# Kernel tuning notes

Measured on AMD Instinct MI355X. Metric: run time of the kernel, lower is better.

## Reference

```python
"""Hybrid interleaved decoder trunk: 4 post-norm (DeepNorm) layers alternating RWKV-7 time mixing (layers 0, 2) and causal differential attention with a shared T5 relative-position bias (layers 1, 3). Every layer is followed by a gated MLP with a causal depthwise conv (width 3) on the gate branch.
Input  x: (BATCH, SEQ, D_MODEL) float32.
Output   : (BATCH, SEQ, D_MODEL) float32.
"""
import math
import jax, jax.numpy as jnp
from jax import lax

D_MODEL = 2048
BATCH = 2
SEQ = 8192
DEPTH = 4

N_MIXERS = 2
N_RWKV = (DEPTH + 1) // 2
N_DIFF = DEPTH // 2
RWKV_HEAD = 64
RWKV_HEADS = D_MODEL // RWKV_HEAD
LORA_DECAY = 96
LORA_AAA = 96
LORA_MV = 64
LORA_GATE = 128
GN_EPS = 64e-5
DIFF_QK = 128
DIFF_V = 256
DIFF_HEADS = D_MODEL // DIFF_V
Q_BLOCK = 128
REL_BUCKETS = 32
REL_MAX_EXACT = 16
REL_MAX_DIST = 128
D_FF = ((8 * D_MODEL // 3 + 127) // 128) * 128
CONV_W = 3
LN_EPS = 1e-5
ALPHA = (2 * DEPTH) ** 0.25
BETA = (8 * DEPTH) ** -0.25


def layer_norm(x, g, b):
    xf = x.astype(jnp.float32)
    mu = xf.mean(-1, keepdims=True)
    var = jnp.square(xf - mu).mean(-1, keepdims=True)
    return ((xf - mu) * lax.rsqrt(var + LN_EPS) * g + b).astype(x.dtype)


def token_shift(x):
    return jnp.pad(x, ((0, 0), (1, 0), (0, 0)))[:, :-1]


def wkv7_scan(r, decay, k, v, a_vec, b_vec):
    """RWKV-7 state recurrence. All inputs (B, T, H, N). State S: (B, H, N_v, N_k).
    S_t = S_{t-1} (diag(w_t) + a_t^T b_t) + v_t^T k_t ;  y_t = S_t r_t."""
    B, T, H, N = r.shape

    def step(S, inp):
        r_t, w_t, k_t, v_t, a_t, b_t = inp
        sa = jnp.einsum('bhij,bhj->bhi', S, a_t)
        S = S * w_t[:, :, None, :] + sa[..., None] * b_t[:, :, None, :] + v_t[..., None] * k_t[:, :, None, :]
        y = jnp.einsum('bhij,bhj->bhi', S, r_t)
        return S, y

    xs = tuple(jnp.moveaxis(t.astype(jnp.float32), 1, 0) for t in (r, decay, k, v, a_vec, b_vec))
    S0 = jnp.zeros((B, H, N, N), jnp.float32)
    _, y = lax.scan(step, S0, xs)
    return jnp.moveaxis(y, 0, 1)


def rwkv7_mix(x, v_first, vres, mu, w_rkv, w0, w1, w2, a0, a1, a2, g1, g2, k_k, k_a, r_k, lnx_g, lnx_b, w_o):
    B, T, D = x.shape
    H, N = RWKV_HEADS, RWKV_HEAD
    xx = token_shift(x) - x
    xr, xw, xk, xv, xa, xg = (x + xx * mu[i] for i in range(6))
    r = xr @ w_rkv[0]
    k = xk @ w_rkv[1]
    v = xv @ w_rkv[2]
    w = -jax.nn.softplus(-(w0 + jnp.tanh(xw @ w1) @ w2)) - 0.5
    if vres is None:
        v_first = v
    else:
        v0, v1, v2 = vres
        v = v + (v_first - v) * jax.nn.sigmoid(v0 + (xv @ v1) @ v2)
    a = jax.nn.sigmoid(a0 + (xa @ a1) @ a2)
    g = jax.nn.sigmoid(xg @ g1) @ g2
    kk = (k * k_k).reshape(B, T, H, N).astype(jnp.float32)
    kk = kk / jnp.maximum(jnp.sqrt(jnp.sum(kk * kk, -1, keepdims=True)), 1e-12)
    k = k * (1 + (a - 1) * k_a)
    r_h = r.reshape(B, T, H, N)
    k_h = k.reshape(B, T, H, N)
    v_h = v.reshape(B, T, H, N)
    a_h = a.reshape(B, T, H, N).astype(jnp.float32)
    decay = jnp.exp(-jnp.exp(w.astype(jnp.float32))).reshape(B, T, H, N)
    y = wkv7_scan(r_h, decay, k_h, v_h, -kk, kk * a_h)
    mean = y.mean(-1, keepdims=True)
    var = jnp.square(y - mean).mean(-1, keepdims=True)
    y = ((y - mean) * lax.rsqrt(var + GN_EPS)).reshape(B, T, D) * lnx_g + lnx_b
    bonus = jnp.sum(r_h * k_h * r_k, -1, keepdims=True) * v_h
    y = (y + bonus.reshape(B, T, D)).astype(x.dtype)
    return (y * g) @ w_o, v_first


def rel_bucket(dist):
    n = jnp.maximum(dist, 0)
    large = REL_MAX_EXACT + (jnp.log(jnp.maximum(n, 1).astype(jnp.float32) / REL_MAX_EXACT)
                             / math.log(REL_MAX_DIST / REL_MAX_EXACT)
                             * (REL_BUCKETS - REL_MAX_EXACT)).astype(jnp.int32)
    large = jnp.minimum(large, REL_BUCKETS - 1)
    return jnp.where(n < REL_MAX_EXACT, n, large)


def diff_attn_mix(x, w_qkv, lam, subln_g, w_o, rel_bias, lambda_init):
    B, T, D = x.shape
    H = DIFF_HEADS
    q, k, v = jnp.split(x @ w_qkv, 3, axis=-1)
    q = q.reshape(B, T, H, 2, DIFF_QK) * (DIFF_QK ** -0.5)
    k = k.reshape(B, T, H, 2, DIFF_QK)
    v = v.reshape(B, T, H, DIFF_V)
    lamf = lam.astype(jnp.float32)
    lam_full = jnp.exp(jnp.sum(lamf[0] * lamf[1])) - jnp.exp(jnp.sum(lamf[2] * lamf[3])) + lambda_init
    k_pos = jnp.arange(T)
    n_blk = T // Q_BLOCK

    def block(i):
        start = i * Q_BLOCK
        q_blk = lax.dynamic_slice_in_dim(q, start, Q_BLOCK, axis=1)
        s = jnp.einsum('bqhcd,bkhcd->bhcqk', q_blk, k).astype(jnp.float32)
        dist = (start + jnp.arange(Q_BLOCK))[:, None] - k_pos[None, :]
        bias = jnp.transpose(rel_bias[rel_bucket(dist)], (2, 0, 1))
        s = s + bias[None, :, None].astype(jnp.float32)
        s = jnp.where(dist >= 0, s, -1e30)
        p = jax.nn.softmax(s, axis=-1)
        attn = p[:, :, 0] - lam_full * p[:, :, 1]
        return jnp.einsum('bhqk,bkhd->bqhd', attn.astype(v.dtype), v)

    o = lax.map(block, jnp.arange(n_blk))
    o = jnp.moveaxis(o, 0, 1).reshape(B, T, H, DIFF_V).astype(jnp.float32)
    o = o * lax.rsqrt(jnp.mean(o * o, -1, keepdims=True) + LN_EPS) * subln_g * (1.0 - lambda_init)
    return o.reshape(B, T, D).astype(x.dtype) @ w_o


def conv_glu(x, w_up, conv_w, conv_b, w_down):
    T = x.shape[1]
    u, g = jnp.split(x @ w_up, 2, axis=-1)
    gp = jnp.pad(g, ((0, 0), (CONV_W - 1, 0), (0, 0)))
    gc = conv_b
    for j in range(CONV_W):
        gc = gc + gp[:, j:j + T] * conv_w[j]
    return (u * jax.nn.gelu(gc)) @ w_down


def setup_inputs(seed: int = 0) -> dict:
    key = jax.random.key(seed)
    ks = iter(jax.random.split(key, 40))
    nrm = lambda shape, s: jax.random.normal(next(ks), shape, jnp.float32) * s
    D, H, N, F = D_MODEL, RWKV_HEADS, RWKV_HEAD, D_FF
    nv = max(N_RWKV - 1, 1)
    ramp = (jnp.arange(D, dtype=jnp.float32) / (D - 1)) ** 0.85
    return {
        "x": nrm((BATCH, SEQ, D), 1.0),
        "ln_g": 1.0 + nrm((DEPTH, 2, D), 0.05),
        "ln_b": nrm((DEPTH, 2, D), 0.02),
        "rw_mu": jax.random.uniform(next(ks), (N_RWKV, 6, D), jnp.float32),
        "rw_w_rkv": nrm((N_RWKV, 3, D, D), D ** -0.5),
        "rw_w0": -6.0 + 5.0 * ramp[None] + nrm((N_RWKV, D), 0.1),
        "rw_w1": nrm((N_RWKV, D, LORA_DECAY), D ** -0.5),
        "rw_w2": nrm((N_RWKV, LORA_DECAY, D), 0.1 * LORA_DECAY ** -0.5),
        "rw_a0": nrm((N_RWKV, D), 0.1),
        "rw_a1": nrm((N_RWKV, D, LORA_AAA), D ** -0.5),
        "rw_a2": nrm((N_RWKV, LORA_AAA, D), 0.3 * LORA_AAA ** -0.5),
        "rw_v0": nrm((nv, D), 0.1),
        "rw_v1": nrm((nv, D, LORA_MV), D ** -0.5),
        "rw_v2": nrm((nv, LORA_MV, D), 0.3 * LORA_MV ** -0.5),
        "rw_g1": nrm((N_RWKV, D, LORA_GATE), D ** -0.5),
        "rw_g2": nrm((N_RWKV, LORA_GATE, D), LORA_GATE ** -0.5),
        "rw_k_k": 0.85 + nrm((N_RWKV, D), 0.05),
        "rw_k_a": 1.0 + nrm((N_RWKV, D), 0.05),
        "rw_r_k": nrm((N_RWKV, H, N), 0.1),
        "rw_lnx_g": 1.0 + nrm((N_RWKV, D), 0.05),
        "rw_lnx_b": nrm((N_RWKV, D), 0.02),
        "rw_w_o": nrm((N_RWKV, D, D), BETA * D ** -0.5),
        "da_w_qkv": nrm((N_DIFF, D, 3 * D), D ** -0.5),
        "da_lam": nrm((N_DIFF, 4, DIFF_QK), 0.1),
        "da_subln_g": 1.0 + nrm((N_DIFF, DIFF_V), 0.05),
        "da_w_o": nrm((N_DIFF, D, D), BETA * D ** -0.5),
        "rel_bias": nrm((REL_BUCKETS, DIFF_HEADS), 0.5),
        "ff_w_up": nrm((DEPTH, D, 2 * F), D ** -0.5),
        "ff_conv_w": nrm((DEPTH, CONV_W, F), CONV_W ** -0.5),
        "ff_conv_b": nrm((DEPTH, F), 0.02),
        "ff_w_down": nrm((DEPTH, F, D), BETA * F ** -0.5),
    }


def reference(x, ln_g, ln_b, rw_mu, rw_w_rkv, rw_w0, rw_w1, rw_w2, rw_a0, rw_a1, rw_a2,
              rw_v0, rw_v1, rw_v2, rw_g1, rw_g2, rw_k_k, rw_k_a, rw_r_k, rw_lnx_g, rw_lnx_b, rw_w_o,
              da_w_qkv, da_lam, da_subln_g, da_w_o, rel_bias,
              ff_w_up, ff_conv_w, ff_conv_b, ff_w_down):
    v_first = None
    for i in range(DEPTH):
        j = i // N_MIXERS
        if i % N_MIXERS == 0:
            vres = None if j == 0 else (rw_v0[j - 1], rw_v1[j - 1], rw_v2[j - 1])
            h, v_first = rwkv7_mix(x, v_first, vres, rw_mu[j], rw_w_rkv[j], rw_w0[j], rw_w1[j], rw_w2[j],
                                   rw_a0[j], rw_a1[j], rw_a2[j], rw_g1[j], rw_g2[j], rw_k_k[j], rw_k_a[j],
                                   rw_r_k[j], rw_lnx_g[j], rw_lnx_b[j], rw_w_o[j])
        else:
            lambda_init = 0.8 - 0.6 * math.exp(-0.3 * i)
            h = diff_attn_mix(x, da_w_qkv[j], da_lam[j], da_subln_g[j], da_w_o[j], rel_bias, lambda_init)
        x = layer_norm(ALPHA * x + h, ln_g[i, 0], ln_b[i, 0])
        x = layer_norm(ALPHA * x + conv_glu(x, ff_w_up[i], ff_conv_w[i], ff_conv_b[i], ff_w_down[i]),
                       ln_g[i, 1], ln_b[i, 1])
    return x
```

## Files before the change

kernel.hip:

```cpp
#include <hip/hip_runtime.h>
#include <hip/hip_cooperative_groups.h>
#include <cstdio>
namespace cg = cooperative_groups;

#define LAS __attribute__((address_space(3)))
#define GAS __attribute__((address_space(1)))
typedef _Float16 h16;
typedef _Float16 h16x8 __attribute__((ext_vector_type(8)));
typedef _Float16 h16x4 __attribute__((ext_vector_type(4)));
typedef float f32x4 __attribute__((ext_vector_type(4)));
typedef float f32x2 __attribute__((ext_vector_type(2)));
typedef float f32x16 __attribute__((ext_vector_type(16)));
typedef unsigned u32x4 __attribute__((ext_vector_type(4)));

constexpr int MTOK = 16384, DM = 2048, SEQ = 8192, FF = 5504, LDC1 = 7168;
constexpr float ALPHA = 1.681792830507429f;
constexpr float LOG2E = 1.4426950408889634f;
constexpr float QSCALE = 0.08838834764831845f * LOG2E;
constexpr int LDS_BYTES = 157696;
#define PROBE_MASK 0x0000

constexpr size_t W_B1 = 0, W_B2 = 29360128, W_WO = 33554432, W_UP = 41943040, W_DN = 87031808;
constexpr size_t WS_W16 = 0, WS_X = 117440512, WS_PRE = WS_X + 134217728, WS_XH = WS_PRE + 134217728, WS_VF = WS_XH + 67108864,
                 WS_R1 = WS_VF + 67108864, WS_R2 = WS_R1 + 402653184, WS_Y = WS_R2 + 234881024, WS_BAR = WS_Y + 134217728, WS_END = WS_BAR + 16384;
constexpr size_t R1_DEC = 0, R1_A = 134217728, R1_G = R1_A + 67108864, R1_AA = R1_G + 67108864, R1_YG = R1_AA + 67108864;

struct Params {
    const float* in[31];
    float* out;
    unsigned char* ws;
    int ph_lo, ph_hi;
};

__device__ __forceinline__ int otid() { int t = (int)threadIdx.x; asm volatile("" : "+v"(t)); return t; }
__device__ __forceinline__ int obid() { int t = (int)blockIdx.x; asm volatile("" : "+s"(t)); return t; }
__device__ __forceinline__ float wave_sum(float x) {
#pragma unroll
    for (int o = 32; o >= 1; o >>= 1) x += __shfl_xor(x, o);
    return x;
}
__device__ __forceinline__ float grp16_sum(float x) {
#pragma unroll
    for (int o = 8; o >= 1; o >>= 1) x += __shfl_xor(x, o);
    return x;
}
template <int CTRL> __device__ __forceinline__ float dpp_f(float x) { return __int_as_float(__builtin_amdgcn_update_dpp(0, __float_as_int(x), CTRL, 0xF, 0xF, true)); }
__device__ __forceinline__ float row16_sum(float x) { x += dpp_f<0xB1>(x); x += dpp_f<0x4E>(x); x += dpp_f<0x141>(x); x += dpp_f<0x140>(x); return x; }
__device__ __forceinline__ float sigmoidf_(float x) { return 1.0f / (1.0f + __expf(-x)); }

namespace pg8 {
constexpr int BM = 256, BK = 64, HALF = 128, HTB = HALF * BK * 2, NXCD = 8, WGM = 4;
__device__ __forceinline__ int lds_byte(int r, int c) { const int st = (r >> 4) * 2 + (c >> 5), rr = r & 15, cc = c & 31, ob = rr * 64 + cc * 2; return st * 1024 + (ob ^ (((ob >> 9) & 1) << 5)); }
__device__ __forceinline__ void stage_rc(int b, int& R, int& C) { const int st = b / 1024, sb = b % 1024, swz = sb ^ (((sb >> 9) & 1) << 5); R = (st >> 1) * 16 + swz / 64; C = (st & 1) * 32 + (swz % 64) / 2; }
__device__ __forceinline__ int perm32(int rho) { const int n = rho >> 4, i = rho & 15; return 8 * (i >> 2) + 4 * n + (i & 3); }
struct Unit { int pm, pn; };
struct Order {
    int nM, nN, nwg, G, c;
    __device__ void init(int M, int N, int G_, int c_) { nM = M / BM; nN = N / BM; nwg = nM * nN; G = G_; c = c_; }
    __device__ bool next(int i, Unit& u) const {
        const long L = (long)i * G + c; if (L >= nwg) return false;
        int wgid = (int)L; { const int q = nwg / NXCD, r = nwg % NXCD, xcd = wgid % NXCD, off = wgid / NXCD; wgid = (xcd < r ? xcd * (q + 1) : r * (q + 1) + (xcd - r) * q) + off; }
        const int nig = WGM * nN, gid = wgid / nig, fm = gid * WGM, gsz = (nM - fm) < WGM ? (nM - fm) : WGM;
        u.pm = fm + ((wgid % nig) % gsz); u.pn = (wgid % nig) / gsz; return true;
    }
};

template <class Epi, class AMap>
__device__ __forceinline__ void gemm_phase(LAS unsigned char* lds, const AMap am, const int lda, const h16* Bt, const int ldb, const int M, const int N, const int K, const Epi& E) {
    const int tid = otid(), wid = __builtin_amdgcn_readfirstlane(tid >> 6), lane = tid & 63, wr = wid >> 2, wc = wid & 3, fr = lane & 15, fq = lane >> 4;
    const int nt = K / BK;
    Order S; S.init(M, N, (int)gridDim.x, obid());
    unsigned voffA[2], voffB[2];
#pragma unroll
    for (int i = 0; i < 2; ++i) { int R, C; stage_rc(tid * 16 + i * 8192, R, C); const int Rb = Epi::PERM ? ((R & ~31) + perm32(R & 31)) : R;
        voffA[i] = (unsigned)(R * lda + C) * 2u; voffB[i] = (unsigned)(Rb * ldb + C) * 2u; }
    const size_t kstep = (size_t)(BK * 2);
    const size_t hstepA = (size_t)HALF * lda * 2, hstepB = (size_t)HALF * ldb * 2;
    const size_t tstepA = 2 * hstepA, tstepB = 2 * hstepB;
    const unsigned ldsw = (unsigned)wid * 1024u;
    const int aoff = lds_byte(wr * 64 + fr, fq * 8), boff = lds_byte(wc * 32 + fr, fq * 8);
#define PG8_SA(b, h) (((b) * 2 + (h)) * HTB)
#define PG8_SB(b, h) ((4 + (b) * 2 + (h)) * HTB)
#define PG8_STAGE(bufoff, gbase, voff) do { _Pragma("unroll") for (int _i = 0; _i < 2; ++_i) \
        __builtin_amdgcn_global_load_lds((const unsigned*)((const char*)(gbase) + (voff)[_i]), (LAS unsigned*)(lds + (bufoff) + ldsw + _i * 8192), 16, 0, 0); } while (0)
#define PG8_LDA(dst, b, h) do { _Pragma("unroll") for (int m = 0; m < 4; ++m) _Pragma("unroll") for (int k = 0; k < 2; ++k) dst[m][k] = *(const LAS h16x8*)(lds + PG8_SA(b, h) + aoff + m * 2048 + k * 1024); } while (0)
#define PG8_LDB(dst, b, h) do { _Pragma("unroll") for (int n = 0; n < 2; ++n) _Pragma("unroll") for (int k = 0; k < 2; ++k) dst[n][k] = *(const LAS h16x8*)(lds + PG8_SB(b, h) + boff + n * 2048 + k * 1024); } while (0)
#define PG8_MMA(ai, bj, At, Bt_) do { __builtin_amdgcn_s_setprio(1); _Pragma("unroll") for (int m = 0; m < 4; ++m) _Pragma("unroll") for (int n = 0; n < 2; ++n) _Pragma("unroll") for (int k = 0; k < 2; ++k) \
        acc[ai][bj][m][n] = __builtin_amdgcn_mfma_f32_16x16x32_f16(Bt_[n][k], At[m][k], acc[ai][bj][m][n], 0, 0, 0); __builtin_amdgcn_s_setprio(0); } while (0)
#define PG8_WAIT_V(n) asm volatile("s_waitcnt vmcnt(" #n ")" ::: "memory")
#define PG8_WAIT_L(n) asm volatile("s_waitcnt lgkmcnt(" #n ")" ::: "memory")
#define PG8_BAR __builtin_amdgcn_s_barrier()
#define PG8_SCHED __builtin_amdgcn_sched_barrier(0)
    Unit cur, nxt; int ui = 0;
    if (!S.next(0, cur)) return;
    f32x4 acc[2][2][4][2];
#pragma unroll
    for (int a = 0; a < 2; ++a)
#pragma unroll
        for (int b = 0; b < 2; ++b)
#pragma unroll
            for (int m = 0; m < 4; ++m)
#pragma unroll
                for (int n = 0; n < 2; ++n) acc[a][b][m][n] = (f32x4){0.f, 0.f, 0.f, 0.f};
    h16x8 At[4][2], B0[2][2], B1[2][2];
    const char* cA = am(cur.pn) + (size_t)cur.pm * tstepA; const char* cB = (const char*)Bt + (size_t)cur.pn * tstepB;
    PG8_STAGE(PG8_SB(0, 0), cB, voffB); PG8_STAGE(PG8_SA(0, 0), cA, voffA); PG8_STAGE(PG8_SB(0, 1), cB + hstepB, voffB); PG8_STAGE(PG8_SA(0, 1), cA + hstepA, voffA);
    if (wr == 1) PG8_BAR;
    PG8_WAIT_V(4); PG8_BAR;
    PG8_STAGE(PG8_SB(1, 0), cB + kstep, voffB); PG8_STAGE(PG8_SA(1, 0), cA + kstep, voffA); PG8_STAGE(PG8_SB(1, 1), cB + hstepB + kstep, voffB);
    PG8_WAIT_V(6); PG8_BAR;
    for (;;) {
        const bool has_next = S.next(ui + 1, nxt);
        const char* nA = has_next ? am(nxt.pn) + (size_t)nxt.pm * tstepA : cA; const char* nB = has_next ? (const char*)Bt + (size_t)nxt.pn * tstepB : cB;
#pragma unroll 1
        for (int t = 0; t < nt; t += 2) {
            const bool last = (t == nt - 2);
            const char* a1 = cA + (size_t)(t + 1) * kstep;
            const char* a2 = last ? nA : cA + (size_t)(t + 2) * kstep; const char* b2 = last ? nB : cB + (size_t)(t + 2) * kstep;
            const char* a3 = a2 + kstep; const char* b3 = b2 + kstep;
            PG8_LDB(B0, 0, 0); PG8_SCHED; PG8_LDA(At, 0, 0); PG8_STAGE(PG8_SA(1, 1), a1 + hstepA, voffA);
            PG8_WAIT_L(8); PG8_BAR; PG8_WAIT_L(0); PG8_MMA(0, 0, At, B0); PG8_BAR; PG8_SCHED;
            PG8_LDB(B1, 0, 1); PG8_STAGE(PG8_SB(0, 0), b2, voffB);
            PG8_BAR; PG8_WAIT_L(0); PG8_MMA(0, 1, At, B1); PG8_BAR;
            PG8_LDA(At, 0, 1); PG8_STAGE(PG8_SA(0, 0), a2, voffA);
            PG8_BAR; PG8_WAIT_L(0); PG8_MMA(1, 0, At, B0); PG8_BAR; PG8_SCHED;
            PG8_STAGE(PG8_SB(0, 1), b2 + hstepB, voffB);
            PG8_WAIT_V(6); PG8_BAR; PG8_MMA(1, 1, At, B1); PG8_BAR;
            PG8_LDB(B0, 1, 0); PG8_SCHED; PG8_LDA(At, 1, 0); PG8_STAGE(PG8_SA(0, 1), a2 + hstepA, voffA);
            PG8_WAIT_L(8); PG8_BAR; PG8_WAIT_L(0); PG8_MMA(0, 0, At, B0); PG8_BAR; PG8_SCHED;
            PG8_LDB(B1, 1, 1); PG8_STAGE(PG8_SB(1, 0), b3, voffB);
            PG8_BAR; PG8_WAIT_L(0); PG8_MMA(0, 1, At, B1); PG8_BAR;
            PG8_LDA(At, 1, 1); PG8_STAGE(PG8_SA(1, 0), a3, voffA);
            PG8_BAR; PG8_WAIT_L(0); PG8_MMA(1, 0, At, B0); PG8_BAR; PG8_SCHED;
            PG8_STAGE(PG8_SB(1, 1), b3 + hstepB, voffB);
            PG8_WAIT_V(6); PG8_BAR; PG8_MMA(1, 1, At, B1); PG8_BAR;
        }
        E(acc, cur, wr, wc, fr, fq);
        if (!has_next) break;
#pragma unroll
        for (int a = 0; a < 2; ++a)
#pragma unroll
            for (int b = 0; b < 2; ++b)
#pragma unroll
                for (int m = 0; m < 4; ++m)
#pragma unroll
                    for (int n = 0; n < 2; ++n) acc[a][b][m][n] = (f32x4){0.f, 0.f, 0.f, 0.f};
        cur = nxt; cA = nA; cB = nB; ++ui;
    }
    PG8_WAIT_V(0);
    if (wr == 0) PG8_BAR;
    PG8_BAR;
#undef PG8_SA
#undef PG8_SB
#undef PG8_STAGE
#undef PG8_LDA
#undef PG8_LDB
#undef PG8_MMA
#undef PG8_WAIT_V
#undef PG8_WAIT_L
#undef PG8_BAR
#undef PG8_SCHED
}
}
using pg8::Unit;

__device__ __forceinline__ u32x4 pack8(f32x4 a, f32x4 b) {
    h16x8 v = {(h16)a[0], (h16)a[1], (h16)a[2], (h16)a[3], (h16)b[0], (h16)b[1], (h16)b[2], (h16)b[3]};
    return __builtin_bit_cast(u32x4, v);
}

struct AMapOne { const char* A; __device__ __forceinline__ const char* operator()(int) const { return A; } };
struct AMapMix {
    const char* A;
    __device__ __forceinline__ const char* operator()(int pn) const {
        int idx; if (pn < 8) idx = 0; else if (pn < 16) idx = 2; else if (pn < 24) idx = 3; else if (pn == 24) idx = 1; else if (pn == 25) idx = 4; else if (pn == 26) idx = 5; else idx = 3;
        return A + (size_t)idx * ((size_t)MTOK * DM * 2);
    }
};
struct AMapLora {
    const char* C1;
    __device__ __forceinline__ const char* operator()(int pn) const { return C1 + (size_t)(6144 + 256 * (pn >> 3)) * 2; }
};

#define EPI_ROWS_PERM  const int row0 = u.pm * 256 + wr * 64 + fr; const int colt = u.pn * 256 + wc * 32 + 8 * fq;
struct EpiH16 {
    static constexpr bool PERM = true;
    h16* O; int ldc;
    __device__ __forceinline__ void operator()(const f32x4 (&acc)[2][2][4][2], const Unit& u, int wr, int wc, int fr, int fq) const {
        EPI_ROWS_PERM
#pragma unroll
        for (int ai = 0; ai < 2; ++ai)
#pragma unroll
            for (int m = 0; m < 4; ++m) { h16* rowp = O + (size_t)(row0 + ai * 128 + m * 16) * ldc + colt;
#pragma unroll
                for (int bj = 0; bj < 2; ++bj) *(u32x4*)(rowp + bj * 128) = pack8(acc[ai][bj][m][0], acc[ai][bj][m][1]); }
    }
};
struct EpiG1 {
    static constexpr bool PERM = true;
    h16* O;
// ... 425 lines not shown
#pragma unroll
                    for (int i = 1; i < 4; ++i) acc4 += *(LAS f32x4*)(yp + (((i + (o >> 2)) & 3) << 2));
                    Y[(row0 + (size_t)c * CH + ys) * DM + h * 64 + q * 16 + yr] = (acc4[0] + acc4[1]) + (acc4[2] + acc4[3]);
                }
            };
            const int lw = (lt >> 6), wgl = item * 4 + lw;
            LAS h16* ctile = (LAS h16*)(lds + 2 * BUF * 4) + lw * 512;
            f32x4 cv0 = (f32x4){0.f, 0.f, 0.f, 0.f}, cv1 = cv0; h16* cdst = nullptr;
            auto cvt_issue = [&](int tix) {
                constexpr int T0 = 128 * 192, T1 = 128 * 64, T2 = 128 * 344, T3 = 344 * 64;
                cdst = nullptr;
                if (tix >= T0 + T1 + 2 * (T2 + T3)) return;
                const float* src; h16* dst; int Ks, Ns, rm = 0, t = tix;
                if (t >= T0 + T1 + T2 + T3) {
                    t -= T0 + T1 + T2 + T3;
                    if (t < T2) { src = sUP0; dst = (h16*)(Wc + W_UP); Ks = DM; Ns = 2 * FF; rm = 1; }
                    else { t -= T2; src = sDN0; dst = (h16*)(Wc + W_DN); Ks = FF; Ns = DM; }
                }
                else if (t < T0) { src = sQKV; dst = (h16*)(Wn + W_B1); Ks = DM; Ns = 6144; }
                else if (t < T0 + T1) { t -= T0; src = sWO; dst = (h16*)(Wn + W_WO); Ks = DM; Ns = DM; }
                else if (t < T0 + T1 + T2) { t -= T0 + T1; src = sUP; dst = (h16*)(Wn + W_UP); Ks = DM; Ns = 2 * FF; rm = 1; }
                else { t -= T0 + T1 + T2; src = sDN; dst = (h16*)(Wn + W_DN); Ks = FF; Ns = DM; }
                const int tk = Ks >> 4, k0 = (t % tk) * 16, n0 = (t / tk) * 32;
                const int ln = lt & 63, kr = ln >> 3, nc = (ln & 7) * 4;
                cv0 = *(const f32x4*)(src + (size_t)(k0 + kr) * Ns + n0 + nc); cv1 = *(const f32x4*)(src + (size_t)(k0 + kr + 8) * Ns + n0 + nc);
                const int n = ln & 31, hf = ln >> 5, no = n0 + n;
                const int nd = rm == 0 ? no : (no < FF ? (no >> 7) * 256 + (no & 127) : ((no - FF) >> 7) * 256 + 128 + ((no - FF) & 127));
                cdst = dst + (size_t)nd * Ks + k0 + hf * 8;
            };
            auto cvt_finish = [&]() {
                if (cdst == nullptr) return;
                const int ln = lt & 63, kr = ln >> 3, nc = (ln & 7) * 4;
#pragma unroll
                for (int e = 0; e < 4; ++e) { ctile[(nc + e) * 16 + kr] = (h16)cv0[e]; ctile[(nc + e) * 16 + kr + 8] = (h16)cv1[e]; }
                asm volatile("s_waitcnt lgkmcnt(0)" ::: "memory");
                const h16x8 o = *(LAS h16x8*)(ctile + (ln & 31) * 16 + (ln >> 5) * 8);
                *(h16x8*)cdst = o;
                asm volatile("s_waitcnt lgkmcnt(0)" ::: "memory");
            };
            { const StReg R0 = gload(0); lwrite(R0, 0); }
            StReg RA = gload(1);
            __syncthreads();
            for (int c = 0; c < NCH; ++c) {
                StReg RB = RA;
                if (c + 2 < NCH) RB = gload(c + 2);
                if (c + 1 < NCH) lwrite(RA, (c + 1) & 1);
                if (c > 0) yout(c - 1, (c - 1) & 1);
                if (Wn) { cvt_finish(); cvt_issue(wgl + 1024 * c); }
                asm volatile("s_waitcnt lgkmcnt(0)" ::: "memory");
                __builtin_amdgcn_s_barrier();
                asm volatile("" ::: "memory");
                RA = RB;
            }
            yout(NCH - 1, (NCH - 1) & 1);
            if (Wn) cvt_finish();
        } else {
            const int jg = lane & 15, rl = wid * 4 + (lane >> 4);
            f32x2 Sa = (f32x2){0.f, 0.f}, Sb = (f32x2){0.f, 0.f};
            float sa = 0.f;
            __syncthreads();
            for (int c = 0; c < NCH; ++c) {
                LAS float* Bf = L + (c & 1) * BUF;
                LAS float* vec = Bf + jg * 4;
                f32x4 r4 = *(LAS f32x4*)(vec + 0 * 2048), w4 = *(LAS f32x4*)(vec + 1 * 2048), k4 = *(LAS f32x4*)(vec + 2 * 2048), a4 = *(LAS f32x4*)(vec + 3 * 2048), b4 = *(LAS f32x4*)(vec + 4 * 2048);
                float v = Bf[10240 + rl], cn = Bf[18944];
#pragma unroll 1
                for (int s0 = 0; s0 < CH; s0 += 8) {
                    float yv[8];
#pragma unroll
                    for (int u = 0; u < 8; ++u) {
                        const int s = s0 + u, sn = (s + 1 < CH) ? s + 1 : CH - 1;
                        const f32x4 r4n = *(LAS f32x4*)(vec + 0 * 2048 + sn * 64), w4n = *(LAS f32x4*)(vec + 1 * 2048 + sn * 64), k4n = *(LAS f32x4*)(vec + 2 * 2048 + sn * 64),
                                    a4n = *(LAS f32x4*)(vec + 3 * 2048 + sn * 64), b4n = *(LAS f32x4*)(vec + 4 * 2048 + sn * 64);
                        const float vn = Bf[10240 + sn * 16 + rl], cnn = Bf[18944 + sn];
                        const f32x2 aL = {a4[0], a4[1]}, aH = {a4[2], a4[3]}, wL = {w4[0], w4[1]}, wH = {w4[2], w4[3]}, kL = {k4[0], k4[1]}, kH = {k4[2], k4[3]},
                                    bL = {b4[0], b4[1]}, bH = {b4[2], b4[3]}, rL = {r4[0], r4[1]}, rH = {r4[2], r4[3]};
                        const f32x2 uL = Sa * wL + kL * v, uH = Sb * wH + kH * v;
                        const f32x2 dz = uL * aL + uH * aH;
                        const float z = row16_sum(dz[0] + dz[1]);
                        Sa = bL * sa + uL; Sb = bH * sa + uH;
                        const f32x2 dr = Sa * rL + Sb * rH;
                        yv[u] = dr[0] + dr[1];
                        sa = z + cn * sa;
                        r4 = r4n; w4 = w4n; k4 = k4n; a4 = a4n; b4 = b4n; v = vn; cn = cnn;
                    }
#pragma unroll
                    for (int u = 0; u < 8; ++u) Bf[10752 + ((s0 + u) * 16 + rl) * 16 + jg] = yv[u];
                }
                __syncthreads();
            }
        }
    }
}

__device__ __forceinline__ void gn_phase(const float* Y, const h16* C1, const h16* Gb, h16* YG, const float* r_k, const float* lnx_g, const float* lnx_b, h16* VFw) {
    const int lane = otid() & 63, gw = obid() * 8 + (otid() >> 6), GW = gridDim.x * 8;
    for (int row = gw; row < MTOK; row += GW) {
#pragma unroll
        for (int i = 0; i < 8; ++i) {
            const int c = i * 256 + lane * 4;
            const f32x4 y = *(const f32x4*)(Y + (size_t)row * DM + c);
            const h16x4 rh = *(const h16x4*)(C1 + (size_t)row * LDC1 + c), kh = *(const h16x4*)(C1 + (size_t)row * LDC1 + 2048 + c), vh = *(const h16x4*)(C1 + (size_t)row * LDC1 + 4096 + c);
            const h16x4 gh = *(const h16x4*)(Gb + (size_t)row * DM + c);
            const f32x4 rk = *(const f32x4*)(r_k + c), lg = *(const f32x4*)(lnx_g + c), lb = *(const f32x4*)(lnx_b + c);
            float s = (y[0] + y[1]) + (y[2] + y[3]);
            const float mean = grp16_sum(s) * (1.0f / 64.0f);
            const f32x4 d = y - mean;
            float qv = (d[0] * d[0] + d[1] * d[1]) + (d[2] * d[2] + d[3] * d[3]);
            const float rstd = rsqrtf(grp16_sum(qv) * (1.0f / 64.0f) + 64e-5f);
            float bs = 0.f;
#pragma unroll
            for (int e = 0; e < 4; ++e) bs += (float)rh[e] * (float)kh[e] * rk[e];
            bs = grp16_sum(bs);
            h16x4 o;
#pragma unroll
            for (int e = 0; e < 4; ++e) o[e] = (h16)((d[e] * rstd * lg[e] + lb[e] + bs * (float)vh[e]) * (float)gh[e]);
            *(h16x4*)(YG + (size_t)row * DM + c) = o;
            if (VFw) *(h16x4*)(VFw + (size_t)row * DM + c) = vh;
        }
    }
}

__device__ __forceinline__ void convglu_phase(const h16* U, h16* ACT, const float* cw, const float* cb) {
    constexpr int NCG = FF / 8, RC = 16, NT = (MTOK / RC) * NCG;
    for (int task = obid() * 512 + otid(); task < NT; task += gridDim.x * 512) {
        const int cgi = task % NCG, rc = task / NCG, f = cgi * 8, m0 = rc * RC;
        float w0[8], w1[8], w2[8], bb[8], g1[8], g2[8];
#pragma unroll
        for (int e = 0; e < 8; ++e) { w0[e] = cw[f + e]; w1[e] = cw[FF + f + e]; w2[e] = cw[2 * FF + f + e]; bb[e] = cb[f + e]; g1[e] = 0.f; g2[e] = 0.f; }
        if ((m0 & (SEQ - 1)) != 0) {
            const h16x8 a = *(const h16x8*)(U + (size_t)(m0 - 1) * (2 * FF) + FF + f), c2 = *(const h16x8*)(U + (size_t)(m0 - 2) * (2 * FF) + FF + f);
#pragma unroll
            for (int e = 0; e < 8; ++e) { g1[e] = (float)a[e]; g2[e] = (float)c2[e]; }
        }
        for (int r = 0; r < RC; ++r) {
            const size_t m = (size_t)(m0 + r);
            const h16x8 uh = *(const h16x8*)(U + m * (2 * FF) + f), gh = *(const h16x8*)(U + m * (2 * FF) + FF + f);
            h16x8 o;
#pragma unroll
            for (int e = 0; e < 8; ++e) {
                const float g0 = (float)gh[e];
                const float gc = bb[e] + g2[e] * w0[e] + g1[e] * w1[e] + g0 * w2[e];
                const float z = 1.5957691216057308f * (gc + 0.044715f * gc * gc * gc);
                const float ge = gc / (1.0f + __expf(-z));
                o[e] = (h16)((float)uh[e] * ge);
                g2[e] = g1[e]; g1[e] = g0;
            }
            *(h16x8*)(ACT + m * FF + f) = o;
        }
    }
}

__device__ __forceinline__ void attn_phase(LAS unsigned char* lds, const h16* Qb, const h16* Kb, const h16* Vt, h16* AO, const float* rel_bias, const float* lam, const float* subg, float lambda_init) {
    const int wid = __builtin_amdgcn_readfirstlane(otid() >> 6), rg = wid & 3, mp = wid >> 2;
    LAS float* lut = (LAS float*)(lds + 131072);
    LAS float* osh = (LAS float*)lds;
    for (int vc = obid(); vc < 256; vc += gridDim.x) {
        const int bh = vc & 15, jj = vc >> 4, b = bh >> 3, h = bh & 7;
        for (int it = 0; it < 4; ++it) {
            const int qb = it == 0 ? 63 - jj : (it == 1 ? 32 + jj : (it == 2 ? 31 - jj : jj));
            __syncthreads();
            const int tid = otid(), lane = tid & 63, l32 = lane & 31, hh = lane >> 5;
            const int xk = l32 & 15, yv = (l32 >> 2) & 3;
            if (tid <= 128) {
                const float* rbp_ = rel_bias; asm volatile("" : "+s"(rbp_)); const GAS float* rbp = (const GAS float*)rbp_;
                float val = 0.f;
                if (tid < 128) { int bk = tid; if (tid >= 16) { bk = 16 + (int)(__logf((float)tid * (1.0f / 16.0f)) / 2.0794415416798357f * 16.0f); bk = bk > 31 ? 31 : bk; }
                    val = (rbp[bk * 8 + h] - rbp[31 * 8 + h]) * LOG2E; }
                lut[tid] = val;
            }
            const int q0 = qb * 128, qrow = q0 + 32 * rg + l32;
            const size_t tokbase = (size_t)b * SEQ;
            LAS unsigned char* qs = lds + 65536 + wid * 8192 + lane * 16;
            { const h16* qp = Qb + (tokbase + qrow) * DM + h * 256 + mp * 128 + hh * 8;
              h16x8 qf[8];
#pragma unroll
              for (int k = 0; k < 8; ++k) qf[k] = *(const h16x8*)(qp + k * 16);
#pragma unroll
              for (int k = 0; k < 8; ++k) *(LAS h16x8*)(qs + k * 1024) = qf[k]; }
            f32x16 O[8];
#pragma unroll
            for (int i = 0; i < 8; ++i)
#pragma unroll
                for (int r = 0; r < 16; ++r) O[i][r] = 0.f;
            float mrun = -1e30f, lrun = 0.f;
            const int nks = 4 * qb + 4;
            const int kkey = wid * 2 + (lane >> 5);
            const h16* kg = Kb + (tokbase + kkey) * DM + h * 256 + (((lane & 31) ^ (kkey & 15)) << 3);
            const int vdv = wid * 16 + (lane >> 2);
            const h16* vg = Vt + ((size_t)((b * 8 + h) * 256) + vdv) * SEQ + (((lane & 3) ^ ((lane >> 4) & 3)) << 3);
#define ATT_ISSUE(KS, BUF) do { _Pragma("unroll") for (int _i = 0; _i < 2; ++_i) \
                __builtin_amdgcn_global_load_lds((const unsigned*)(kg + (size_t)(32 * (KS) + 16 * _i) * DM), (LAS unsigned*)((BUF) + (_i * 8 + wid) * 1024), 16, 0, 0); \
              _Pragma("unroll") for (int _i = 0; _i < 2; ++_i) \
                __builtin_amdgcn_global_load_lds((const unsigned*)(vg + (size_t)(128 * _i) * SEQ + 32 * (KS)), (LAS unsigned*)((BUF) + 16384 + (_i * 8 + wid) * 1024), 16, 0, 0); } while (0)
#define ATT_SCHED __builtin_amdgcn_sched_barrier(0)
            ATT_ISSUE(0, lds);
            asm volatile("s_waitcnt vmcnt(0)" ::: "memory");
            __syncthreads();
            for (int ks = 0; ks < nks; ++ks) {
                LAS unsigned char* cb = lds + (ks & 1) * 32768; LAS unsigned char* nb = lds + ((ks & 1) ^ 1) * 32768;
                if (ks + 1 < nks) ATT_ISSUE(ks + 1, nb);
                if (ks <= 4 * qb + rg) {
                    const bool near = ks >= 4 * qb - 4;
                    LAS unsigned char* kp_ = cb + l32 * 512 + mp * 256;
                    LAS unsigned char* vp_ = cb + 16384 + l32 * 64;
                    const int vo0 = ((0 + hh) ^ yv) << 4, vo1 = ((2 + hh) ^ yv) << 4;
                    h16x8 A0[4], A1[4];
#define LDQK(A, G) do { A[0] = *(LAS h16x8*)(kp_ + (((4 * (G) + hh) ^ xk) << 4)); A[1] = *(LAS h16x8*)(qs + (2 * (G)) * 1024); \
                        A[2] = *(LAS h16x8*)(kp_ + (((4 * (G) + 2 + hh) ^ xk) << 4)); A[3] = *(LAS h16x8*)(qs + (2 * (G) + 1) * 1024); } while (0)
#define LDV(A, D0, VO) do { _Pragma("unroll") for (int _d = 0; _d < 4; ++_d) A[_d] = *(LAS h16x8*)(vp_ + ((D0) + _d) * 2048 + (VO)); } while (0)
#define MMQK(A) do { S0 = __builtin_amdgcn_mfma_f32_32x32x16_f16(A[0], A[1], S0, 0, 0, 0); S0 = __builtin_amdgcn_mfma_f32_32x32x16_f16(A[2], A[3], S0, 0, 0, 0); } while (0)
#define MMV(A, D0, P) do { _Pragma("unroll") for (int _d = 0; _d < 4; ++_d) O[(D0) + _d] = __builtin_amdgcn_mfma_f32_32x32x16_f16(A[_d], P, O[(D0) + _d], 0, 0, 0); } while (0)
                    f32x16 S0;
#pragma unroll
                    for (int r = 0; r < 16; ++r) S0[r] = 0.f;
                    LDQK(A0, 0); ATT_SCHED;
                    LDQK(A1, 1); ATT_SCHED; MMQK(A0); ATT_SCHED;
                    LDQK(A0, 2); ATT_SCHED; MMQK(A1); ATT_SCHED;
                    LDQK(A1, 3); ATT_SCHED; MMQK(A0); ATT_SCHED;
                    LDV(A0, 0, vo0); ATT_SCHED; MMQK(A1); ATT_SCHED;
                    if (near) {
#pragma unroll
                        for (int r = 0; r < 16; ++r) {
                            const int kp = 32 * ks + (r >> 2) * 8 + hh * 4 + (r & 3); const int d0 = qrow - kp;
                            const int di = d0 < 0 ? 0 : (d0 > 128 ? 128 : d0);
                            const float bv = lut[di];
                            S0[r] = d0 < 0 ? -1e30f : S0[r] + bv;
                        }
                    }
                    float mt = S0[0];
#pragma unroll
                    for (int r = 1; r < 16; ++r) mt = fmaxf(mt, S0[r]);
                    if (__builtin_amdgcn_ballot_w64(mt - mrun > 10.0f) != 0ull) {
                        const float mo = fmaxf(mt, __shfl_xor(mt, 32));
                        const float mn = fmaxf(mrun, mo);
                        const float al = __builtin_amdgcn_exp2f(mrun - mn);
                        mrun = mn; lrun *= al;
#pragma unroll
                        for (int i = 0; i < 8; ++i) O[i] = O[i] * al;
                    }
                    float ps = 0.f;
#pragma unroll
                    for (int r = 0; r < 16; ++r) { S0[r] = __builtin_amdgcn_exp2f(S0[r] - mrun); ps += S0[r]; }
                    lrun += ps;
                    h16x8 P0, P1;
#pragma unroll
                    for (int e = 0; e < 8; ++e) { P0[e] = (h16)S0[e]; P1[e] = (h16)S0[8 + e]; }
                    ATT_SCHED;
                    LDV(A1, 4, vo0); ATT_SCHED; MMV(A0, 0, P0); ATT_SCHED;
                    LDV(A0, 0, vo1); ATT_SCHED; MMV(A1, 4, P0); ATT_SCHED;
                    LDV(A1, 4, vo1); ATT_SCHED; MMV(A0, 0, P1); ATT_SCHED;
                    MMV(A1, 4, P1);
#undef LDQK
#undef LDV
#undef MMQK
#undef MMV
                }
                asm volatile("s_waitcnt vmcnt(0)" ::: "memory");
                __syncthreads();
            }
#undef ATT_ISSUE
#undef ATT_SCHED
            lrun += __shfl_xor(lrun, 32);
            const float inv = 1.0f / lrun;
            const int lane2 = otid() & 63, l32b = lane2 & 31, hhb = lane2 >> 5;
            const int obase = (rg * 8) * 16 * 64 + lane2;
            if (mp == 1) {
                float lf;
                { const float* lmp_ = lam; asm volatile("" : "+s"(lmp_)); const GAS float* lmp = (const GAS float*)lmp_;
                  float s1 = 0.f, s2 = 0.f; for (int i = lane2; i < 128; i += 64) { s1 += lmp[i] * lmp[128 + i]; s2 += lmp[256 + i] * lmp[384 + i]; }
                  s1 = wave_sum(s1); s2 = wave_sum(s2); lf = __expf(s1) - __expf(s2) + lambda_init; }
                const float sc = inv * lf;
#pragma unroll
                for (int dvb = 0; dvb < 8; ++dvb)
#pragma unroll
                    for (int r = 0; r < 16; ++r) osh[obase + (dvb * 16 + r) * 64] = O[dvb][r] * sc;
            }
            __syncthreads();
            if (mp == 0) {
                const float* sgp_ = subg; asm volatile("" : "+s"(sgp_)); const GAS float* sgp = (const GAS float*)sgp_;
                float ss = 0.f;
#pragma unroll
                for (int dvb = 0; dvb < 8; ++dvb)
#pragma unroll
                    for (int r = 0; r < 16; ++r) { const float o = O[dvb][r] * inv - osh[obase + (dvb * 16 + r) * 64]; O[dvb][r] = o; ss += o * o; }
                ss += __shfl_xor(ss, 32);
                const float rms = rsqrtf(ss * (1.0f / 256.0f) + 1e-5f) * (1.0f - lambda_init);
                h16* op = AO + ((size_t)b * SEQ + q0 + 32 * rg + l32b) * DM + h * 256 + hhb * 4;
#pragma unroll
                for (int dvb = 0; dvb < 8; ++dvb)
#pragma unroll
                    for (int rq = 0; rq < 4; ++rq) {
                        const int dv0 = dvb * 32 + rq * 8;
                        const f32x4 sg = *(const GAS f32x4*)(sgp + dv0 + hhb * 4);
                        h16x4 o = {(h16)(O[dvb][rq * 4 + 0] * rms * sg[0]), (h16)(O[dvb][rq * 4 + 1] * rms * sg[1]), (h16)(O[dvb][rq * 4 + 2] * rms * sg[2]), (h16)(O[dvb][rq * 4 + 3] * rms * sg[3])};
                        *(h16x4*)(op + dv0) = o;
                    }
            }
        }
    }
}

#define XB_TMO      128
#define XB_XCNT(j)  (256  + 64 * (j))
#define XB_XSUB(j)  (1280 + 64 * (j))
#define XB_XGEN(j)  (2304 + 64 * (j))
#define XB_TOP      3328
#define XB_TOPGEN   3392
#define XCD_BAR_WORDS 3456
#define XB_SPIN_CAP (1u << 18)

__device__ __forceinline__ unsigned xb_ld(unsigned* p)              { return __hip_atomic_load(p, __ATOMIC_RELAXED, __HIP_MEMORY_SCOPE_AGENT); }
__device__ __forceinline__ unsigned xb_add(unsigned* p, unsigned v) { return __hip_atomic_fetch_add(p, v, __ATOMIC_RELAXED, __HIP_MEMORY_SCOPE_AGENT); }
__device__ __forceinline__ unsigned xb_xcc_id() { return (unsigned)__builtin_amdgcn_s_getreg((3 << 11) | 20) & 0xFu; }
#define XB_SPIN(cond, bar) do { unsigned _sp = 0; while (cond) { __builtin_amdgcn_s_sleep(1); \
    if ((++_sp & 255u) == 0u) { if (xb_ld(&(bar)[XB_TMO])) break; if (_sp > XB_SPIN_CAP) { atomicAdd(&(bar)[XB_TMO], 1u); break; } } } } while (0)

struct XcdBarrier {
    unsigned* bar; unsigned x;
    volatile LAS unsigned* st;
};

__device__ __forceinline__ XcdBarrier xcd_barrier_post(unsigned* bar, volatile LAS unsigned* st) {
    XcdBarrier b; b.bar = bar; b.x = xb_xcc_id(); b.st = st;
    if (threadIdx.x == 0) (void)xb_add(&bar[XB_XCNT(b.x)], 1u);
    return b;
}
__device__ __forceinline__ void xcd_barrier_complete(unsigned* bar, unsigned x, unsigned& nloc, unsigned& nx) {
    const unsigned G = gridDim.x * gridDim.y * gridDim.z;
    unsigned sum, cnt, mine, sp = 0u;
    for (;;) {
        sum = 0u; cnt = 0u; mine = 0u;
#pragma unroll
        for (unsigned j = 0; j < 16; ++j) { const unsigned c = xb_ld(&bar[XB_XCNT(j)]); sum += c; cnt += (c > 0u) ? 1u : 0u; mine = (j == x) ? c : mine; }
        if (sum == G) break;
        __builtin_amdgcn_s_sleep(1);
        if ((++sp & 255u) == 0u) { if (xb_ld(&bar[XB_TMO])) break; if (sp > XB_SPIN_CAP) { atomicAdd(&bar[XB_TMO], 1u); break; } }
    }
    nloc = mine > 0u ? mine : 1u; nx = cnt > 0u ? cnt : 1u;
}

__device__ __forceinline__ void xcd_barrier(const XcdBarrier& b) {
    asm volatile("s_waitcnt vmcnt(0)" ::: "memory");
    __syncthreads();
    if (threadIdx.x == 0) {
        unsigned* bar = b.bar;
        __builtin_amdgcn_s_waitcnt(0);
        unsigned nloc = b.st[0], nx = b.st[1];
        if (nloc == 0u) { xcd_barrier_complete(bar, b.x, nloc, nx); b.st[0] = nloc; b.st[1] = nx; }
        const unsigned old = xb_add(&bar[XB_XSUB(b.x)], 1u);
        const unsigned gen = old / nloc;
        if (old + 1u == (gen + 1u) * nloc) {
            __builtin_amdgcn_fence(__ATOMIC_RELEASE, "agent");
            asm volatile("s_waitcnt vmcnt(0)" ::: "memory");
            const unsigned og = xb_add(&bar[XB_TOP], 1u);
            const unsigned tg = og / nx;
            if (og + 1u == (tg + 1u) * nx) xb_add(&bar[XB_TOPGEN], 1u);
            else XB_SPIN(xb_ld(&bar[XB_TOPGEN]) == tg, bar);
            __builtin_amdgcn_fence(__ATOMIC_ACQUIRE, "agent");
            xb_add(&bar[XB_XGEN(b.x)], 1u);
            asm volatile("s_waitcnt vmcnt(0)" ::: "memory");
        } else {
            XB_SPIN(xb_ld(&bar[XB_XGEN(b.x)]) == gen, bar);
            __builtin_amdgcn_fence(__ATOMIC_ACQUIRE, "agent");
            asm volatile("s_waitcnt vmcnt(0)" ::: "memory");
        }
    }
    __syncthreads();
}


__device__ __forceinline__ void gbar(unsigned* ctr, unsigned target) {
    asm volatile("s_waitcnt vmcnt(0)" ::: "memory");
    __syncthreads();
    if (threadIdx.x == 0) {
        __builtin_amdgcn_fence(__ATOMIC_RELEASE, "agent");
        asm volatile("s_waitcnt vmcnt(0)" ::: "memory");
        __hip_atomic_fetch_add(ctr, 1u, __ATOMIC_RELAXED, __HIP_MEMORY_SCOPE_AGENT);
        while (__hip_atomic_load(ctr, __ATOMIC_RELAXED, __HIP_MEMORY_SCOPE_AGENT) < target) __builtin_amdgcn_s_sleep(1);
        __builtin_amdgcn_fence(__ATOMIC_ACQUIRE, "agent");
        asm volatile("s_waitcnt vmcnt(0)" ::: "memory");
    }
    __syncthreads();
}

#ifndef ONLY_GI
#define ENG(k) true
#else
#define ENG(k) ((k) == ONLY_GI)
#endif
#ifndef ONLY_KIND
#define EN(k) true
#else
#define EN(k) ((k) == ONLY_KIND)
#endif
__global__ void __launch_bounds__(512, 2) fwd_megakernel(Params p) {
    extern __shared__ __attribute__((aligned(16))) unsigned char shm[];
    LAS unsigned char* lds = (LAS unsigned char*)shm;
    cg::grid_group grid = cg::this_grid();
    unsigned char* ws = p.ws;
    h16* PRE = (h16*)(ws + WS_PRE); h16* XH = (h16*)(ws + WS_XH); h16* VF = (h16*)(ws + WS_VF);
    unsigned char* R1 = ws + WS_R1; unsigned char* R2 = ws + WS_R2; float* Y = (float*)(ws + WS_Y);
    h16* MIX = (h16*)R1; h16* SIDE = (h16*)R1; h16* AO = (h16*)R1;
    h16* DEC = (h16*)(R1 + R1_DEC); h16* Ab = (h16*)(R1 + R1_A); h16* Gb = (h16*)(R1 + R1_G); h16* AA = (h16*)(R1 + R1_AA); h16* YG = (h16*)(R1 + R1_YG);
    h16* C1 = (h16*)R2; h16* ACT = (h16*)R2; h16* Qb = (h16*)R2; h16* Kb = Qb + (size_t)MTOK * DM; h16* Vt = Kb + (size_t)MTOK * DM;

    volatile LAS unsigned* xst = (volatile LAS unsigned*)(lds + LDS_BYTES - 16);
    if (threadIdx.x == 0) { xst[0] = 0u; xst[1] = 0u; }
    __syncthreads();
    const XcdBarrier xb = xcd_barrier_post((unsigned*)(ws + WS_BAR), xst);
    for (int ph = p.ph_lo; ph < p.ph_hi; ++ph) {
        int layer, kind;
        if (ph < 11) { layer = 0; kind = (int)((0xDCBA9854210ull >> (4 * ph)) & 15ull); }
        else if (ph < 19) { layer = 1; kind = (int)((0xDCBA9876ull >> (4 * (ph - 11))) & 15ull); }
        else if (ph < 29) { layer = 2; kind = (int)((0xDCBA985421ull >> (4 * (ph - 19))) & 15ull); }
// ... 94 lines not shown
```

Baseline: 11.03 ms.

## Use 64-key attention tiles with register-resident Q and DPP wave reductions

The attention phase now stages 64 keys per iteration instead of 32, with larger K/V double buffers (64 KB each) and a new V swizzle. This halves the number of barrier and wait round-trips per query block. Q fragments are kept in registers rather than reread from LDS on every key step, and the explicit sched_barrier interleaving is removed in favour of compiler scheduling. wave_sum and grp16_sum are rewritten to use DPP row reductions. In exchange, register pressure rises from holding Q, and the manual MFMA/LDS overlap scheduling is lost.

```diff
diff --git a/kernel.hip b/kernel.hip
--- a/kernel.hip
+++ b/kernel.hip
@@ -34,18 +34,10 @@
 
 __device__ __forceinline__ int otid() { int t = (int)threadIdx.x; asm volatile("" : "+v"(t)); return t; }
 __device__ __forceinline__ int obid() { int t = (int)blockIdx.x; asm volatile("" : "+s"(t)); return t; }
-__device__ __forceinline__ float wave_sum(float x) {
-#pragma unroll
-    for (int o = 32; o >= 1; o >>= 1) x += __shfl_xor(x, o);
-    return x;
-}
-__device__ __forceinline__ float grp16_sum(float x) {
-#pragma unroll
-    for (int o = 8; o >= 1; o >>= 1) x += __shfl_xor(x, o);
-    return x;
-}
 template <int CTRL> __device__ __forceinline__ float dpp_f(float x) { return __int_as_float(__builtin_amdgcn_update_dpp(0, __float_as_int(x), CTRL, 0xF, 0xF, true)); }
 __device__ __forceinline__ float row16_sum(float x) { x += dpp_f<0xB1>(x); x += dpp_f<0x4E>(x); x += dpp_f<0x141>(x); x += dpp_f<0x140>(x); return x; }
+__device__ __forceinline__ float grp16_sum(float x) { return row16_sum(x); }
+__device__ __forceinline__ float wave_sum(float x) { x = row16_sum(x); x += __shfl_xor(x, 16); x += __shfl_xor(x, 32); return x; }
 __device__ __forceinline__ float sigmoidf_(float x) { return 1.0f / (1.0f + __expf(-x)); }
 
 namespace pg8 {
@@ -777,8 +769,9 @@
 }
 
 __device__ __forceinline__ void attn_phase(LAS unsigned char* lds, const h16* Qb, const h16* Kb, const h16* Vt, h16* AO, const float* rel_bias, const float* lam, const float* subg, float lambda_init) {
+    constexpr int STG = 65536;
     const int wid = __builtin_amdgcn_readfirstlane(otid() >> 6), rg = wid & 3, mp = wid >> 2;
-    LAS float* lut = (LAS float*)(lds + 131072);
+    LAS float* lut = (LAS float*)(lds + 2 * STG);
     LAS float* osh = (LAS float*)lds;
     for (int vc = obid(); vc < 256; vc += gridDim.x) {
         const int bh = vc & 15, jj = vc >> 4, b = bh >> 3, h = bh & 7;
@@ -786,7 +779,11 @@
             const int qb = it == 0 ? 63 - jj : (it == 1 ? 32 + jj : (it == 2 ? 31 - jj : jj));
             __syncthreads();
             const int tid = otid(), lane = tid & 63, l32 = lane & 31, hh = lane >> 5;
-            const int xk = l32 & 15, yv = (l32 >> 2) & 3;
+            const int kkey = wid * 2 + (lane >> 5);
+            const int kseg = (lane & 31) ^ (kkey & 15);
+            const int vdv = wid * 8 + (lane >> 3);
+            const int vseg = (lane & 7) ^ ((vdv >> 1) & 7);
+            const int xk = l32 & 15, yv = (l32 >> 1) & 7;
             if (tid <= 128) {
                 const float* rbp_ = rel_bias; asm volatile("" : "+s"(rbp_)); const GAS float* rbp = (const GAS float*)rbp_;
                 float val = 0.f;
@@ -796,96 +793,86 @@
             }
             const int q0 = qb * 128, qrow = q0 + 32 * rg + l32;
             const size_t tokbase = (size_t)b * SEQ;
-            LAS unsigned char* qs = lds + 65536 + wid * 8192 + lane * 16;
+            h16x8 Qf[8];
             { const h16* qp = Qb + (tokbase + qrow) * DM + h * 256 + mp * 128 + hh * 8;
-              h16x8 qf[8];
-#pragma unroll
-              for (int k = 0; k < 8; ++k) qf[k] = *(const h16x8*)(qp + k * 16);
-#pragma unroll
-              for (int k = 0; k < 8; ++k) *(LAS h16x8*)(qs + k * 1024) = qf[k]; }
+#pragma unroll
+              for (int ks = 0; ks < 8; ++ks) Qf[ks] = *(const h16x8*)(qp + ks * 16); }
             f32x16 O[8];
 #pragma unroll
             for (int i = 0; i < 8; ++i)
 #pragma unroll
                 for (int r = 0; r < 16; ++r) O[i][r] = 0.f;
             float mrun = -1e30f, lrun = 0.f;
-            const int nks = 4 * qb + 4;
-            const int kkey = wid * 2 + (lane >> 5);
-            const h16* kg = Kb + (tokbase + kkey) * DM + h * 256 + (((lane & 31) ^ (kkey & 15)) << 3);
-            const int vdv = wid * 16 + (lane >> 2);
-            const h16* vg = Vt + ((size_t)((b * 8 + h) * 256) + vdv) * SEQ + (((lane & 3) ^ ((lane >> 4) & 3)) << 3);
-#define ATT_ISSUE(KS, BUF) do { _Pragma("unroll") for (int _i = 0; _i < 2; ++_i) \
-                __builtin_amdgcn_global_load_lds((const unsigned*)(kg + (size_t)(32 * (KS) + 16 * _i) * DM), (LAS unsigned*)((BUF) + (_i * 8 + wid) * 1024), 16, 0, 0); \
-              _Pragma("unroll") for (int _i = 0; _i < 2; ++_i) \
-                __builtin_amdgcn_global_load_lds((const unsigned*)(vg + (size_t)(128 * _i) * SEQ + 32 * (KS)), (LAS unsigned*)((BUF) + 16384 + (_i * 8 + wid) * 1024), 16, 0, 0); } while (0)
-#define ATT_SCHED __builtin_amdgcn_sched_barrier(0)
+            const int nkt = 2 * qb + 2;
+            const h16* kg = Kb + (tokbase + kkey) * DM + h * 256 + kseg * 8;
+            const h16* vg = Vt + ((size_t)((b * 8 + h) * 256) + vdv) * SEQ + vseg * 8;
+#define ATT_ISSUE(KT, BUF) do { _Pragma("unroll") for (int _i = 0; _i < 4; ++_i) \
+                __builtin_amdgcn_global_load_lds((const unsigned*)(kg + (size_t)(64 * (KT) + 16 * _i) * DM), (LAS unsigned*)((BUF) + (_i * 8 + wid) * 1024), 16, 0, 0); \
+              _Pragma("unroll") for (int _i = 0; _i < 4; ++_i) \
+                __builtin_amdgcn_global_load_lds((const unsigned*)(vg + (size_t)(64 * _i) * SEQ + 64 * (KT)), (LAS unsigned*)((BUF) + 32768 + (_i * 8 + wid) * 1024), 16, 0, 0); } while (0)
             ATT_ISSUE(0, lds);
             asm volatile("s_waitcnt vmcnt(0)" ::: "memory");
             __syncthreads();
-            for (int ks = 0; ks < nks; ++ks) {
-                LAS unsigned char* cb = lds + (ks & 1) * 32768; LAS unsigned char* nb = lds + ((ks & 1) ^ 1) * 32768;
-                if (ks + 1 < nks) ATT_ISSUE(ks + 1, nb);
-                if (ks <= 4 * qb + rg) {
-                    const bool near = ks >= 4 * qb - 4;
-                    LAS unsigned char* kp_ = cb + l32 * 512 + mp * 256;
-                    LAS unsigned char* vp_ = cb + 16384 + l32 * 64;
-                    const int vo0 = ((0 + hh) ^ yv) << 4, vo1 = ((2 + hh) ^ yv) << 4;
-                    h16x8 A0[4], A1[4];
-#define LDQK(A, G) do { A[0] = *(LAS h16x8*)(kp_ + (((4 * (G) + hh) ^ xk) << 4)); A[1] = *(LAS h16x8*)(qs + (2 * (G)) * 1024); \
-                        A[2] = *(LAS h16x8*)(kp_ + (((4 * (G) + 2 + hh) ^ xk) << 4)); A[3] = *(LAS h16x8*)(qs + (2 * (G) + 1) * 1024); } while (0)
-#define LDV(A, D0, VO) do { _Pragma("unroll") for (int _d = 0; _d < 4; ++_d) A[_d] = *(LAS h16x8*)(vp_ + ((D0) + _d) * 2048 + (VO)); } while (0)
-#define MMQK(A) do { S0 = __builtin_amdgcn_mfma_f32_32x32x16_f16(A[0], A[1], S0, 0, 0, 0); S0 = __builtin_amdgcn_mfma_f32_32x32x16_f16(A[2], A[3], S0, 0, 0, 0); } while (0)
-#define MMV(A, D0, P) do { _Pragma("unroll") for (int _d = 0; _d < 4; ++_d) O[(D0) + _d] = __builtin_amdgcn_mfma_f32_32x32x16_f16(A[_d], P, O[(D0) + _d], 0, 0, 0); } while (0)
-                    f32x16 S0;
-#pragma unroll
-                    for (int r = 0; r < 16; ++r) S0[r] = 0.f;
-                    LDQK(A0, 0); ATT_SCHED;
-                    LDQK(A1, 1); ATT_SCHED; MMQK(A0); ATT_SCHED;
-                    LDQK(A0, 2); ATT_SCHED; MMQK(A1); ATT_SCHED;
-                    LDQK(A1, 3); ATT_SCHED; MMQK(A0); ATT_SCHED;
-                    LDV(A0, 0, vo0); ATT_SCHED; MMQK(A1); ATT_SCHED;
-                    if (near) {
-#pragma unroll
-                        for (int r = 0; r < 16; ++r) {
-                            const int kp = 32 * ks + (r >> 2) * 8 + hh * 4 + (r & 3); const int d0 = qrow - kp;
-                            const int di = d0 < 0 ? 0 : (d0 > 128 ? 128 : d0);
-                            const float bv = lut[di];
-                            S0[r] = d0 < 0 ? -1e30f : S0[r] + bv;
+            for (int kt = 0; kt < nkt; ++kt) {
+                LAS unsigned char* cb = lds + (kt & 1) * STG; LAS unsigned char* nb = lds + ((kt & 1) ^ 1) * STG;
+                const bool near = kt >= 2 * qb - 2;
+                if (kt + 1 < nkt) ATT_ISSUE(kt + 1, nb);
+#pragma unroll
+                for (int kb = 0; kb < 2; ++kb) {
+                    if (64 * kt + 32 * kb <= q0 + 32 * rg + 31) {
+                        f32x16 S0;
+#pragma unroll
+                        for (int r = 0; r < 16; ++r) S0[r] = 0.f;
+                        LAS unsigned char* ks = cb + (32 * kb + l32) * 512 + mp * 256;
+#pragma unroll
+                        for (int k = 0; k < 8; ++k) {
+                            const h16x8 a0 = *(LAS h16x8*)(ks + (((2 * k + hh) ^ xk) << 4));
+                            S0 = __builtin_amdgcn_mfma_f32_32x32x16_f16(a0, Qf[k], S0, 0, 0, 0);
+                        }
+                        if (near) {
+#pragma unroll
+                            for (int r = 0; r < 16; ++r) {
+                                const int kp = 64 * kt + 32 * kb + (r >> 2) * 8 + hh * 4 + (r & 3); const int d0 = qrow - kp;
+                                const int di = d0 < 0 ? 0 : (d0 > 128 ? 128 : d0); const float bv = lut[di];
+                                S0[r] = d0 < 0 ? -1e30f : S0[r] + bv;
+                            }
+                        }
+                        float mt = S0[0];
+#pragma unroll
+                        for (int r = 1; r < 16; ++r) mt = fmaxf(mt, S0[r]);
+                        if (__builtin_amdgcn_ballot_w64(mt - mrun > 10.0f) != 0ull) {
+                            const float mo = fmaxf(mt, __shfl_xor(mt, 32));
+                            const float mn = fmaxf(mrun, mo);
+                            const float al = __builtin_amdgcn_exp2f(mrun - mn);
+                            mrun = mn; lrun *= al;
+#pragma unroll
+                            for (int i = 0; i < 8; ++i) O[i] = O[i] * al;
+                        }
+                        float ps = 0.f;
+#pragma unroll
+                        for (int r = 0; r < 16; ++r) { S0[r] = __builtin_amdgcn_exp2f(S0[r] - mrun); ps += S0[r]; }
+                        lrun += ps;
+                        h16x8 P0, P1;
+#pragma unroll
+                        for (int e = 0; e < 8; ++e) { P0[e] = (h16)S0[e]; P1[e] = (h16)S0[8 + e]; }
+                        LAS unsigned char* vs = cb + 32768 + l32 * 128;
+                        const int vo0 = ((4 * kb + hh) ^ yv) << 4, vo1 = ((4 * kb + 2 + hh) ^ yv) << 4;
+#pragma unroll
+                        for (int dvb = 0; dvb < 8; ++dvb) {
+                            const h16x8 a = *(LAS h16x8*)(vs + dvb * 4096 + vo0);
+                            O[dvb] = __builtin_amdgcn_mfma_f32_32x32x16_f16(a, P0, O[dvb], 0, 0, 0);
+                        }
+#pragma unroll
+                        for (int dvb = 0; dvb < 8; ++dvb) {
+                            const h16x8 a = *(LAS h16x8*)(vs + dvb * 4096 + vo1);
+                            O[dvb] = __builtin_amdgcn_mfma_f32_32x32x16_f16(a, P1, O[dvb], 0, 0, 0);
                         }
                     }
-                    float mt = S0[0];
-#pragma unroll
-                    for (int r = 1; r < 16; ++r) mt = fmaxf(mt, S0[r]);
-                    if (__builtin_amdgcn_ballot_w64(mt - mrun > 10.0f) != 0ull) {
-                        const float mo = fmaxf(mt, __shfl_xor(mt, 32));
-                        const float mn = fmaxf(mrun, mo);
-                        const float al = __builtin_amdgcn_exp2f(mrun - mn);
-                        mrun = mn; lrun *= al;
-#pragma unroll
-                        for (int i = 0; i < 8; ++i) O[i] = O[i] * al;
-                    }
-                    float ps = 0.f;
-#pragma unroll
-                    for (int r = 0; r < 16; ++r) { S0[r] = __builtin_amdgcn_exp2f(S0[r] - mrun); ps += S0[r]; }
-                    lrun += ps;
-                    h16x8 P0, P1;
-#pragma unroll
-                    for (int e = 0; e < 8; ++e) { P0[e] = (h16)S0[e]; P1[e] = (h16)S0[8 + e]; }
-                    ATT_SCHED;
-                    LDV(A1, 4, vo0); ATT_SCHED; MMV(A0, 0, P0); ATT_SCHED;
-                    LDV(A0, 0, vo1); ATT_SCHED; MMV(A1, 4, P0); ATT_SCHED;
-                    LDV(A1, 4, vo1); ATT_SCHED; MMV(A0, 0, P1); ATT_SCHED;
-                    MMV(A1, 4, P1);
-#undef LDQK
-#undef LDV
-#undef MMQK
-#undef MMV
                 }
                 asm volatile("s_waitcnt vmcnt(0)" ::: "memory");
                 __syncthreads();
             }
 #undef ATT_ISSUE
-#undef ATT_SCHED
             lrun += __shfl_xor(lrun, 32);
             const float inv = 1.0f / lrun;
             const int lane2 = otid() & 63, l32b = lane2 & 31, hhb = lane2 >> 5;
```

New measurement: 11.02 ms. About the same (-0.1%).
